# Kernel optimization log

Measured on AMD Instinct MI355X. Metric: run time of the kernel, lower is better.

## Reference

```python
"""Hybrid macaron decoder layer with parallel head groups (Hymba-style integration).

Per layer (pre-RMSNorm everywhere, residual stream shared by all sub-layers):
  x = x + 1/2 * SwiGLU_1(RMSNorm(x))                          # macaron half-step FFN (before mixing)
  h = RMSNorm(x)
  z = h @ W_in   (one combined projection; columns partitioned among head groups)
     -> [u_A | v_A]                 : chunked causal spatial-gating MLP groups (mixer A)
     -> [c_q | c_kv | k_rope]        : multi-head latent attention groups (mixer B)
  y = concat(RMSNorm_g(A(u_A, v_A)), RMSNorm_h(B(c_q, c_kv, k_rope))) @ W_out
  x = x + y
  x = x + 1/2 * SwiGLU_2(RMSNorm(x))                          # macaron half-step FFN (after mixing)

Inputs:  x (BATCH, SEQ, D_MODEL) float32, positions (BATCH, SEQ) int32, per-layer weights
         stacked along a leading DEPTH axis.
Output:  (BATCH, SEQ, D_MODEL) float32.
"""
import jax, jax.numpy as jnp
from jax import lax

D_MODEL = 2048
BATCH = 16
SEQ = 2048
DEPTH = 1

MIX_WIDTH = D_MODEL
GMLP_WIDTH = MIX_WIDTH // 2
GMLP_GROUP_DIM = 128
GMLP_GROUPS = GMLP_WIDTH // GMLP_GROUP_DIM
GMLP_CHUNK = 128
V_HEAD_DIM = 128
MLA_HEADS = (MIX_WIDTH - GMLP_WIDTH) // V_HEAD_DIM
QK_NOPE_DIM = 128
QK_ROPE_DIM = 64
QK_HEAD_DIM = QK_NOPE_DIM + QK_ROPE_DIM
Q_LORA_RANK = 512
KV_LORA_RANK = 512
ROPE_THETA = 10000.0
ATTN_BLOCK = 128
IN_COLS = 2 * GMLP_WIDTH + Q_LORA_RANK + KV_LORA_RANK + QK_ROPE_DIM
D_FF = 5504
EPS = 1e-6


def rmsnorm(x, g):
    """RMS normalisation over the last axis, statistics in float32."""
    x32 = x.astype(jnp.float32)
    y = x32 * lax.rsqrt(jnp.mean(x32 * x32, axis=-1, keepdims=True) + EPS)
    return (y * g.astype(jnp.float32)).astype(x.dtype)


def swiglu(x, w_gate, w_up, w_down):
    return (jax.nn.silu(x @ w_gate) * (x @ w_up)) @ w_down


def rope_tables(positions):
    """positions (B,S) int32 -> cos, sin of shape (B,S,1,QK_ROPE_DIM//2), float32."""
    half = QK_ROPE_DIM // 2
    inv_freq = 1.0 / (ROPE_THETA ** (jnp.arange(half, dtype=jnp.float32) / half))
    ang = positions.astype(jnp.float32)[..., None] * inv_freq
    return jnp.cos(ang)[:, :, None, :], jnp.sin(ang)[:, :, None, :]


def apply_rope(x, cos, sin):
    """Half-split rotary on x (B,S,H,QK_ROPE_DIM)."""
    x1, x2 = jnp.split(x.astype(jnp.float32), 2, axis=-1)
    return jnp.concatenate([x1 * cos - x2 * sin, x2 * cos + x1 * sin], axis=-1).astype(x.dtype)


def gmlp_mixer(z, v_norm_g, w_s, b_s):
    """Chunked causal spatial gating: u * (tril(W_s) v + b) inside each 128-position chunk.
    z: (B,S,2*GMLP_WIDTH); w_s: (G,T,T); b_s: (G,T). Returns (B,S,GMLP_WIDTH)."""
    B, S, _ = z.shape
    z = jax.nn.gelu(z, approximate=False)
    u, v = jnp.split(z, 2, axis=-1)
    v = rmsnorm(v, v_norm_g)
    n_chunks = S // GMLP_CHUNK
    v = v.reshape(B, n_chunks, GMLP_CHUNK, GMLP_GROUPS, GMLP_GROUP_DIM)
    w_causal = jnp.tril(w_s)
    mixed = jnp.einsum('gts,bcsgd->bctgd', w_causal, v) + b_s.T[None, None, :, :, None]
    return u * mixed.reshape(B, S, GMLP_WIDTH)


def mla_mixer(c_q, c_kv, k_rope, cos, sin, q_norm_g, w_q_up, kv_norm_g, w_kv_up,
              q_head_g, k_head_g):
    """Multi-head latent attention with decoupled rotary key and per-head QK RMS-norm.
    c_q (B,S,Q_LORA_RANK), c_kv (B,S,KV_LORA_RANK), k_rope (B,S,QK_ROPE_DIM).
    Returns (B,S,MLA_HEADS,V_HEAD_DIM)."""
    B, S, _ = c_q.shape
    q = (rmsnorm(c_q, q_norm_g) @ w_q_up).reshape(B, S, MLA_HEADS, QK_HEAD_DIM)
    kv = (rmsnorm(c_kv, kv_norm_g) @ w_kv_up).reshape(B, S, MLA_HEADS, QK_NOPE_DIM + V_HEAD_DIM)
    k_nope, v = jnp.split(kv, [QK_NOPE_DIM], axis=-1)
    k_r = jnp.broadcast_to(k_rope[:, :, None, :], (B, S, MLA_HEADS, QK_ROPE_DIM))
    k = jnp.concatenate([k_nope, k_r], axis=-1)
    q = rmsnorm(q, q_head_g)
    k = rmsnorm(k, k_head_g)
    q = jnp.concatenate([q[..., :QK_NOPE_DIM], apply_rope(q[..., QK_NOPE_DIM:], cos, sin)], axis=-1)
    k = jnp.concatenate([k[..., :QK_NOPE_DIM], apply_rope(k[..., QK_NOPE_DIM:], cos, sin)], axis=-1)
    scale = QK_HEAD_DIM ** -0.5
    outs = []
    for i in range(S // ATTN_BLOCK):
        q_blk = q[:, i * ATTN_BLOCK:(i + 1) * ATTN_BLOCK]
        kv_len = (i + 1) * ATTN_BLOCK
        s = jnp.einsum('bqhd,bkhd->bhqk', q_blk, k[:, :kv_len]).astype(jnp.float32) * scale
        q_pos = i * ATTN_BLOCK + jnp.arange(ATTN_BLOCK)
        mask = q_pos[:, None] >= jnp.arange(kv_len)[None, :]
        s = jnp.where(mask[None, None], s, jnp.float32(-1e30))
        p = jax.nn.softmax(s, axis=-1).astype(v.dtype)
        outs.append(jnp.einsum('bhqk,bkhd->bqhd', p, v[:, :kv_len]))
    return jnp.concatenate(outs, axis=1)


def setup_inputs(seed: int = 0) -> dict:
    key = jax.random.key(seed)
    ks = jax.random.split(key, 32)
    f32 = jnp.float32

    def normal(k, shape, scale):
        return jax.random.normal(k, shape, f32) * scale

    def gain(k, shape):
        return 1.0 + 0.05 * jax.random.normal(k, shape, f32)

    L = DEPTH
    x = jax.random.normal(ks[0], (BATCH, SEQ, D_MODEL), f32)
    offsets = jax.random.randint(ks[1], (BATCH, 1), 0, 4096, dtype=jnp.int32)
    positions = (offsets + jnp.arange(SEQ, dtype=jnp.int32)[None, :]).astype(jnp.int32)
    return {
        "x": x,
        "positions": positions,
        "ffn1_norm_g": gain(ks[2], (L, D_MODEL)),
        "ffn1_w_gate": normal(ks[3], (L, D_MODEL, D_FF), D_MODEL ** -0.5),
        "ffn1_w_up": normal(ks[4], (L, D_MODEL, D_FF), D_MODEL ** -0.5),
        "ffn1_w_down": normal(ks[5], (L, D_FF, D_MODEL), D_FF ** -0.5),
        "mix_norm_g": gain(ks[6], (L, D_MODEL)),
        "w_in": normal(ks[7], (L, D_MODEL, IN_COLS), D_MODEL ** -0.5),
        "gmlp_v_norm_g": gain(ks[8], (L, GMLP_WIDTH)),
        "gmlp_w_s": normal(ks[9], (L, GMLP_GROUPS, GMLP_CHUNK, GMLP_CHUNK), 0.5 * GMLP_CHUNK ** -0.5),
        "gmlp_b_s": 1.0 + 0.1 * jax.random.normal(ks[10], (L, GMLP_GROUPS, GMLP_CHUNK), f32),
        "mla_q_norm_g": gain(ks[11], (L, Q_LORA_RANK)),
        "mla_w_q_up": normal(ks[12], (L, Q_LORA_RANK, MLA_HEADS * QK_HEAD_DIM), Q_LORA_RANK ** -0.5),
        "mla_kv_norm_g": gain(ks[13], (L, KV_LORA_RANK)),
        "mla_w_kv_up": normal(ks[14], (L, KV_LORA_RANK, MLA_HEADS * (QK_NOPE_DIM + V_HEAD_DIM)), KV_LORA_RANK ** -0.5),
        "mla_q_head_g": gain(ks[15], (L, QK_HEAD_DIM)),
        "mla_k_head_g": gain(ks[16], (L, QK_HEAD_DIM)),
        "gmlp_out_g": gain(ks[17], (L, GMLP_GROUPS, GMLP_GROUP_DIM)),
        "mla_out_g": gain(ks[18], (L, MLA_HEADS, V_HEAD_DIM)),
        "w_out": normal(ks[19], (L, MIX_WIDTH, D_MODEL), MIX_WIDTH ** -0.5),
        "ffn2_norm_g": gain(ks[20], (L, D_MODEL)),
        "ffn2_w_gate": normal(ks[21], (L, D_MODEL, D_FF), D_MODEL ** -0.5),
        "ffn2_w_up": normal(ks[22], (L, D_MODEL, D_FF), D_MODEL ** -0.5),
        "ffn2_w_down": normal(ks[23], (L, D_FF, D_MODEL), D_FF ** -0.5),
    }


def reference(x, positions, ffn1_norm_g, ffn1_w_gate, ffn1_w_up, ffn1_w_down, mix_norm_g, w_in,
              gmlp_v_norm_g, gmlp_w_s, gmlp_b_s, mla_q_norm_g, mla_w_q_up, mla_kv_norm_g,
              mla_w_kv_up, mla_q_head_g, mla_k_head_g, gmlp_out_g, mla_out_g, w_out,
              ffn2_norm_g, ffn2_w_gate, ffn2_w_up, ffn2_w_down):
    B, S, _ = x.shape
    cos, sin = rope_tables(positions)
    split_pts = [2 * GMLP_WIDTH, 2 * GMLP_WIDTH + Q_LORA_RANK,
                 2 * GMLP_WIDTH + Q_LORA_RANK + KV_LORA_RANK]
    for l in range(DEPTH):
        x = x + 0.5 * swiglu(rmsnorm(x, ffn1_norm_g[l]), ffn1_w_gate[l], ffn1_w_up[l], ffn1_w_down[l])
        h = rmsnorm(x, mix_norm_g[l])
        z = h @ w_in[l]
        z_a, c_q, c_kv, k_rope = jnp.split(z, split_pts, axis=-1)
        y_a = gmlp_mixer(z_a, gmlp_v_norm_g[l], gmlp_w_s[l], gmlp_b_s[l])
        y_a = rmsnorm(y_a.reshape(B, S, GMLP_GROUPS, GMLP_GROUP_DIM), gmlp_out_g[l])
        y_b = mla_mixer(c_q, c_kv, k_rope, cos, sin, mla_q_norm_g[l], mla_w_q_up[l],
                        mla_kv_norm_g[l], mla_w_kv_up[l], mla_q_head_g[l], mla_k_head_g[l])
        y_b = rmsnorm(y_b, mla_out_g[l])
        y = jnp.concatenate([y_a.reshape(B, S, GMLP_WIDTH), y_b.reshape(B, S, MLA_HEADS * V_HEAD_DIM)], axis=-1)
        x = x + y @ w_out[l]
        x = x + 0.5 * swiglu(rmsnorm(x, ffn2_norm_g[l]), ffn2_w_gate[l], ffn2_w_up[l], ffn2_w_down[l])
    return x
```

## Files before the change

kernel.hip:

```cpp
#include <hip/hip_runtime.h>
#include <hip/hip_cooperative_groups.h>
#include <cstdio>
#include <cstdint>
namespace cg = cooperative_groups;

#ifndef MK_MULTI
#define MK_MULTI 0
#endif

constexpr int BATCH = 16, SEQ = 2048, DM = 2048, MTOK = BATCH * SEQ, DFF = 5504, NGU = 2 * DFF;
constexpr int ZLD = 3328;
constexpr int NH = 8, QKD = 192, VD = 128, QW = NH * QKD  ;
constexpr float EPS = 1e-6f;

namespace pg8 {
#define PG8_LAS __attribute__((address_space(3)))
typedef unsigned short bf16_t;
typedef short bf16x8 __attribute__((ext_vector_type(8)));
typedef float f32x4 __attribute__((ext_vector_type(4)));
typedef float f32x2 __attribute__((ext_vector_type(2)));
typedef unsigned u32x4 __attribute__((ext_vector_type(4)));
typedef unsigned u32x2 __attribute__((ext_vector_type(2)));
typedef __bf16 bf16x2_t __attribute__((ext_vector_type(2)));
constexpr int BM = 256, BK = 64, HALF = 128, HTB = HALF * BK * 2  , STAGE_BYTES = 8 * HTB, NXCD = 8, WGM = 8;

__host__ __device__ __forceinline__ int lds_byte(int r, int c) { const int st = (r >> 4) * 2 + (c >> 5), rr = r & 15, cc = c & 31, ob = rr * 64 + cc * 2; return st * 1024 + (ob ^ (((ob >> 9) & 1) << 5)); }
__host__ __device__ __forceinline__ void stage_rc(int b, int& R, int& C) { const int st = b / 1024, sb = b % 1024, swz = sb ^ (((sb >> 9) & 1) << 5); R = (st >> 1) * 16 + swz / 64; C = (st & 1) * 32 + (swz % 64) / 2; }
__host__ __device__ __forceinline__ int perm32(int rho) { const int n = rho >> 4, i = rho & 15; return 8 * (i >> 2) + 4 * n + (i & 3); }

struct Unit { int pm, pn; };
struct Gemm { const bf16_t* A; const bf16_t* Bt; int M, N, K, lda, ldb; };

struct StaticOrder {
    int nM, nN, nwg, G, c;
    __host__ __device__ void init(int M, int N, int G_, int c_) { nM = M / BM; nN = N / BM; nwg = nM * nN; G = G_; c = c_; }
    __host__ __device__ bool next(int i, Unit& u) const {
        const long L = (long)i * G + c; if (L >= nwg) return false;
        int wgid = (int)L; { const int q = nwg / NXCD, r = nwg % NXCD, xcd = wgid % NXCD, off = wgid / NXCD; wgid = (xcd < r ? xcd * (q + 1) : r * (q + 1) + (xcd - r) * q) + off; }
        const int nig = WGM * nN, gid = wgid / nig, fm = gid * WGM, gsz = (nM - fm) < WGM ? (nM - fm) : WGM;
        u.pm = fm + ((wgid % nig) % gsz); u.pn = (wgid % nig) / gsz; return true;
    }
};

__device__ __forceinline__ unsigned cvt_pk_bf16(float lo, float hi) { f32x2 v = {lo, hi}; bf16x2_t b = __builtin_convertvector(v, bf16x2_t); return __builtin_bit_cast(unsigned, b); }
__device__ __forceinline__ f32x2 gelu_pk(f32x2 v) {
    const f32x2 av = __builtin_elementwise_abs(v), d = av * 0.2316418882f + 1.0f;
    f32x2 t; t.x = __builtin_amdgcn_rcpf(d.x); t.y = __builtin_amdgcn_rcpf(d.y);
    f32x2 q = t * 0.5307027145f + (-0.7265760135f); q = q * t + 0.7107068705f; q = q * t + (-0.142248368f); q = q * t + 0.127414796f; q = q * t;
    const f32x2 s = (v * v) * (-0.72134752044f);
    f32x2 e; e.x = __builtin_amdgcn_exp2f(s.x); e.y = __builtin_amdgcn_exp2f(s.y);
    const f32x2 m = v * (q * e), r = v - m;
    f32x2 o; o.x = v.x < 0.f ? m.x : r.x; o.y = v.y < 0.f ? m.y : r.y; return o;
}
__device__ __forceinline__ f32x4 gelu4(f32x4 v) { f32x2 a = gelu_pk((f32x2){v[0], v[1]}), b = gelu_pk((f32x2){v[2], v[3]}); return (f32x4){a.x, a.y, b.x, b.y}; }
__device__ __forceinline__ float silu_mul(float g, float u) { return g * u * __builtin_amdgcn_rcpf(1.0f + __builtin_amdgcn_exp2f(-1.4426950408889634f * g)); }

struct Epi {
    int mode; bf16_t* O; int ldc; const float* base; float* out; float alpha; const float* rs; float rs_invn; bf16_t* xb; float* ss_out;
    __device__ __forceinline__ void operator()(const f32x4 (&acc)[2][2][4][2], const Unit& u, int wr, int wc, int fr, int fq) const {
        const int row0 = u.pm * BM + wr * 64 + fr;
#ifdef FORCE_MODE
        const int mode = FORCE_MODE;
#endif
        if (mode == 3) {
            const int col0 = u.pn * BM + wc * 32 + 4 * fq;
#pragma unroll
            for (int ai = 0; ai < 2; ++ai)
#pragma unroll
                for (int m = 0; m < 4; ++m) { const int row = row0 + ai * HALF + m * 16; const size_t off = (size_t)row * ldc + col0; float ssr = 0.f;
#pragma unroll
                    for (int bj = 0; bj < 2; ++bj)
#pragma unroll
                        for (int n = 0; n < 2; ++n) { const f32x4 bs = *(const f32x4*)(base + off + bj * HALF + n * 16); const f32x4 o = bs + acc[ai][bj][m][n] * alpha; *(f32x4*)(out + off + bj * HALF + n * 16) = o;
                            if (xb) { ssr += (o[0] * o[0] + o[1] * o[1]) + (o[2] * o[2] + o[3] * o[3]); u32x2 w; w.x = cvt_pk_bf16(o[0], o[1]); w.y = cvt_pk_bf16(o[2], o[3]); *(u32x2*)(xb + off + bj * HALF + n * 16) = w; } }
                    if (xb) { ssr += __shfl_xor(ssr, 16); ssr += __shfl_xor(ssr, 32); if (fq == 0) atomicAdd(ss_out + row, ssr); }
                    if (m & 1) asm volatile("" ::: "memory"); }
            return;
        }
        f32x4 cs[2][2];
#pragma unroll
        for (int bj = 0; bj < 2; ++bj)
#pragma unroll
            for (int n = 0; n < 2; ++n) cs[bj][n] = (f32x4){1.f, 1.f, 1.f, 1.f};
        if (mode == 4) {
            const int c0 = u.pn * BM + wc * 32 + 8 * fq;
#pragma unroll
            for (int bj = 0; bj < 2; ++bj)
#pragma unroll
                for (int n = 0; n < 2; ++n) { const f32x4 s = *(const f32x4*)(rs + c0 + bj * HALF + 4 * n);
#pragma unroll
                    for (int i = 0; i < 4; ++i) cs[bj][n][i] = __builtin_amdgcn_rsqf(s[i] * rs_invn + 1e-6f); }
        }
        const bool rowscale = (rs != nullptr) && (mode != 4);
        const bool act = (mode == 1) && (u.pn < 8), stat = (mode == 1) && (u.pn >= 4) && (u.pn < 12);
        float* ssp = ss_out + (u.pn < 8 ? 0 : (u.pn < 10 ? 32768 : 65536));
        const int col0 = (mode == 2 ? u.pn * HALF : u.pn * BM) + wc * 32 + 8 * fq;
#pragma unroll
        for (int ai = 0; ai < 2; ++ai)
#pragma unroll
            for (int m = 0; m < 4; ++m) { const int row = row0 + ai * HALF + m * 16; bf16_t* rowp = O + (size_t)row * ldc + col0;
                float r = 1.0f; if (rowscale) r = __builtin_amdgcn_rsqf(rs[row] * rs_invn + 1e-6f);
                if (mode == 2) {
                    const f32x4 g0 = acc[ai][0][m][0] * r, g1 = acc[ai][0][m][1] * r, u0 = acc[ai][1][m][0] * r, u1 = acc[ai][1][m][1] * r;
                    u32x4 w; w.x = cvt_pk_bf16(silu_mul(g0[0], u0[0]), silu_mul(g0[1], u0[1])); w.y = cvt_pk_bf16(silu_mul(g0[2], u0[2]), silu_mul(g0[3], u0[3]));
                    w.z = cvt_pk_bf16(silu_mul(g1[0], u1[0]), silu_mul(g1[1], u1[1])); w.w = cvt_pk_bf16(silu_mul(g1[2], u1[2]), silu_mul(g1[3], u1[3]));
                    *(u32x4*)rowp = w;
                } else {
                    float ssr = 0.f;
#pragma unroll
                    for (int bj = 0; bj < 2; ++bj) { f32x4 v0 = acc[ai][bj][m][0] * cs[bj][0] * r, v1 = acc[ai][bj][m][1] * cs[bj][1] * r;
                        if (act) { v0 = gelu4(v0); v1 = gelu4(v1); }
                        ssr += (v0[0] * v0[0] + v0[1] * v0[1]) + (v0[2] * v0[2] + v0[3] * v0[3]) + (v1[0] * v1[0] + v1[1] * v1[1]) + (v1[2] * v1[2] + v1[3] * v1[3]);
                        u32x4 w; w.x = cvt_pk_bf16(v0[0], v0[1]); w.y = cvt_pk_bf16(v0[2], v0[3]); w.z = cvt_pk_bf16(v1[0], v1[1]); w.w = cvt_pk_bf16(v1[2], v1[3]);
                        *(u32x4*)(rowp + bj * HALF) = w; }
                    if (stat) { ssr += __shfl_xor(ssr, 16); ssr += __shfl_xor(ssr, 32); if (fq == 0) atomicAdd(ssp + row, ssr); }
                }
            }
    }
};

__device__ __forceinline__ void gemm_phase(PG8_LAS unsigned char* lds, const Gemm g, const StaticOrder& S, const Epi& E, const int tid) {
    const int wid = __builtin_amdgcn_readfirstlane(tid >> 6), lane = tid & 63, wr = wid >> 2, wc = wid & 3, fr = lane & 15, fq = lane >> 4;
    const int K = g.K, nt = K / BK; const bool perm = (E.mode != 3);
    unsigned voffA[2], voffB[2];
#pragma unroll
    for (int i = 0; i < 2; ++i) { int R, C; stage_rc(tid * 16 + i * 8192, R, C); const int Rb = perm ? ((R & ~31) + perm32(R & 31)) : R;
        voffA[i] = (unsigned)(R * g.lda + C) * 2u; voffB[i] = (unsigned)(Rb * g.ldb + C) * 2u; }
    const size_t kstep = (size_t)(BK * 2);
    const size_t hstepA = (size_t)HALF * g.lda * 2, hstepB = (size_t)HALF * g.ldb * 2;
    const size_t tstepA = 2 * hstepA, tstepB = 2 * hstepB;
    const unsigned ldsw = (unsigned)wid * 1024u;
    const int aoff = lds_byte(wr * 64 + fr, fq * 8), boff = lds_byte(wc * 32 + fr, fq * 8);
#define PG8_SA(b, h) (((b) * 2 + (h)) * HTB)
#define PG8_SB(b, h) ((4 + (b) * 2 + (h)) * HTB)
#define PG8_STAGE(bufoff, gbase, voff) do { _Pragma("unroll") for (int _i = 0; _i < 2; ++_i) \
        __builtin_amdgcn_global_load_lds((const unsigned*)((const char*)(gbase) + (voff)[_i]), (PG8_LAS unsigned*)(lds + (bufoff) + ldsw + _i * 8192), 16, 0, 0); } while (0)
#define PG8_LDA(dst, b, h) do { _Pragma("unroll") for (int m = 0; m < 4; ++m) _Pragma("unroll") for (int k = 0; k < 2; ++k) dst[m][k] = *(const PG8_LAS bf16x8*)(lds + PG8_SA(b, h) + aoff + m * 2048 + k * 1024); } while (0)
#define PG8_LDB(dst, b, h) do { _Pragma("unroll") for (int n = 0; n < 2; ++n) _Pragma("unroll") for (int k = 0; k < 2; ++k) dst[n][k] = *(const PG8_LAS bf16x8*)(lds + PG8_SB(b, h) + boff + n * 2048 + k * 1024); } while (0)
#define PG8_MMA(ai, bj, At, Bt) do { __builtin_amdgcn_s_setprio(1); _Pragma("unroll") for (int m = 0; m < 4; ++m) _Pragma("unroll") for (int n = 0; n < 2; ++n) _Pragma("unroll") for (int k = 0; k < 2; ++k) \
        acc[ai][bj][m][n] = __builtin_amdgcn_mfma_f32_16x16x32_bf16(Bt[n][k], At[m][k], acc[ai][bj][m][n], 0, 0, 0); __builtin_amdgcn_s_setprio(0); } while (0)
#define PG8_WAIT_V(n) asm volatile("s_waitcnt vmcnt(" #n ")" ::: "memory")
#define PG8_WAIT_L(n) asm volatile("s_waitcnt lgkmcnt(" #n ")" ::: "memory")
#define PG8_BAR __builtin_amdgcn_s_barrier()
#define PG8_SCHED __builtin_amdgcn_sched_barrier(0)
    Unit cur, nxt; int ui = 0;
    if (!S.next(0, cur)) return;
    f32x4 acc[2][2][4][2];
#pragma unroll
    for (int a = 0; a < 2; ++a)
#pragma unroll
        for (int b = 0; b < 2; ++b)
#pragma unroll
            for (int m = 0; m < 4; ++m)
#pragma unroll
                for (int n = 0; n < 2; ++n) acc[a][b][m][n] = (f32x4){0.f, 0.f, 0.f, 0.f};
    bf16x8 At[4][2], B0[2][2], B1[2][2];
    const char* cA = (const char*)g.A + (size_t)cur.pm * tstepA; const char* cB = (const char*)g.Bt + (size_t)cur.pn * tstepB;
    PG8_STAGE(PG8_SB(0, 0), cB, voffB); PG8_STAGE(PG8_SB(0, 1), cB + hstepB, voffB); PG8_STAGE(PG8_SA(0, 0), cA, voffA); PG8_STAGE(PG8_SA(0, 1), cA + hstepA, voffA);
    if (wr == 1) PG8_BAR;
    PG8_WAIT_V(2); PG8_BAR;
    PG8_STAGE(PG8_SB(1, 0), cB + kstep, voffB); PG8_STAGE(PG8_SA(1, 0), cA + kstep, voffA); PG8_STAGE(PG8_SB(1, 1), cB + hstepB + kstep, voffB);
    PG8_WAIT_V(6); PG8_BAR;
    for (;;) {
        const bool has_next = S.next(ui + 1, nxt);
        const char* nA = has_next ? (const char*)g.A + (size_t)nxt.pm * tstepA : cA; const char* nB = has_next ? (const char*)g.Bt + (size_t)nxt.pn * tstepB : cB;
        for (int t = 0; t < nt; t += 2) {
            const bool last = (t == nt - 2);
            const char* a1 = cA + (size_t)(t + 1) * kstep;
            const char* a2 = last ? nA : cA + (size_t)(t + 2) * kstep; const char* b2 = last ? nB : cB + (size_t)(t + 2) * kstep;
            const char* a3 = a2 + kstep; const char* b3 = b2 + kstep;
            PG8_LDB(B0, 0, 0); PG8_LDB(B1, 0, 1); PG8_SCHED; PG8_LDA(At, 0, 0); PG8_STAGE(PG8_SA(1, 1), a1 + hstepA, voffA);
            PG8_WAIT_V(8); PG8_WAIT_L(0); PG8_BAR; PG8_MMA(0, 0, At, B0); PG8_MMA(0, 1, At, B1); PG8_BAR; PG8_SCHED;
            PG8_LDA(At, 0, 1); PG8_STAGE(PG8_SB(0, 0), b2, voffB); PG8_STAGE(PG8_SB(0, 1), b2 + hstepB, voffB); PG8_STAGE(PG8_SA(0, 0), a2, voffA);
            PG8_WAIT_V(8); PG8_WAIT_L(0); PG8_BAR; PG8_MMA(1, 0, At, B0); PG8_MMA(1, 1, At, B1); PG8_BAR; PG8_SCHED;
            PG8_LDB(B0, 1, 0); PG8_LDB(B1, 1, 1); PG8_SCHED; PG8_LDA(At, 1, 0); PG8_STAGE(PG8_SA(0, 1), a2 + hstepA, voffA);
            PG8_WAIT_V(8); PG8_WAIT_L(0); PG8_BAR; PG8_MMA(0, 0, At, B0); PG8_MMA(0, 1, At, B1); PG8_BAR; PG8_SCHED;
            PG8_LDA(At, 1, 1); PG8_STAGE(PG8_SB(1, 0), b3, voffB); PG8_STAGE(PG8_SB(1, 1), b3 + hstepB, voffB); PG8_STAGE(PG8_SA(1, 0), a3, voffA);
            PG8_WAIT_V(8); PG8_WAIT_L(0); PG8_BAR; PG8_MMA(1, 0, At, B0); PG8_MMA(1, 1, At, B1); PG8_BAR; PG8_SCHED;
        }
        if (wr == 0) PG8_BAR;
        E(acc, cur, wr, wc, fr, fq);
        if (!has_next) break;
#pragma unroll
        for (int a = 0; a < 2; ++a)
#pragma unroll
            for (int b = 0; b < 2; ++b)
#pragma unroll
                for (int m = 0; m < 4; ++m)
#pragma unroll
                    for (int n = 0; n < 2; ++n) acc[a][b][m][n] = (f32x4){0.f, 0.f, 0.f, 0.f};
        cur = nxt; cA = nA; cB = nB; ++ui;
        if (wr == 1) PG8_BAR;
    }
    PG8_WAIT_V(0);
    PG8_BAR;
#undef PG8_SA
#undef PG8_SB
#undef PG8_STAGE
#undef PG8_LDA
#undef PG8_LDB
#undef PG8_MMA
#undef PG8_WAIT_V
#undef PG8_WAIT_L
#undef PG8_BAR
#undef PG8_SCHED
}
}

#define LAS __attribute__((address_space(3)))
typedef unsigned short bf16;
typedef float f32x4 __attribute__((ext_vector_type(4)));
typedef float f32x16 __attribute__((ext_vector_type(16)));
typedef short bf16x8 __attribute__((ext_vector_type(8)));
typedef unsigned u32x4 __attribute__((ext_vector_type(4)));
typedef unsigned u32x2 __attribute__((ext_vector_type(2)));
using pg8::cvt_pk_bf16;
__device__ __forceinline__ float bf_lo(unsigned u) { return __uint_as_float(u << 16); }
__device__ __forceinline__ float bf_hi(unsigned u) { return __uint_as_float(u & 0xffff0000u); }
__device__ __forceinline__ float wave_sum(float v) {
#pragma unroll
    for (int o = 1; o < 64; o <<= 1) v += __shfl_xor(v, o);
    return v;
}

constexpr size_t MiB = 1u << 20;
constexpr size_t WS_WGU1 = 2 * MiB, WS_WD1 = 46 * MiB, WS_WGU2 = 68 * MiB, WS_WD2 = 112 * MiB, WS_WIN = 134 * MiB, WS_WQ = 147 * MiB + MiB / 2, WS_WK = 149 * MiB, WS_WV = 150 * MiB, WS_WOUT = 151 * MiB;
constexpr size_t WS_SS = 0;
constexpr size_t WS_XB2 = 632 * MiB;
constexpr size_t WS_XN = 160 * MiB;
constexpr size_t WS_Y = WS_XN;
constexpr size_t WS_H = 288 * MiB;
constexpr size_t WS_Z = 288 * MiB;
constexpr size_t WS_QRAW = 496 * MiB;
constexpr size_t WS_KRAW = 632 * MiB;
constexpr size_t WS_VT = 696 * MiB;
constexpr size_t WS_Q = 760 * MiB;
constexpr size_t WS_K = 856 * MiB;
constexpr size_t WS_END = 952 * MiB;
static_assert(WS_WGU1 + (size_t)NGU * DM * 2 <= WS_WD1 && WS_WD1 + (size_t)DM * DFF * 2 <= WS_WGU2 && WS_WGU2 + (size_t)NGU * DM * 2 <= WS_WD2 && WS_WD2 + (size_t)DM * DFF * 2 <= WS_WIN, "ws map 1");
static_assert(WS_WIN + (size_t)ZLD * DM * 2 <= WS_WQ && WS_WQ + (size_t)QW * 512 * 2 <= WS_WK && WS_WK + 1024 * 512 * 2 <= WS_WV && WS_WV + 1024 * 512 * 2 <= WS_WOUT && WS_WOUT + (size_t)DM * DM * 2 <= WS_XN, "ws map 2");
static_assert(WS_XN + (size_t)MTOK * DM * 2 <= WS_H && WS_H + (size_t)MTOK * DFF * 2 <= WS_KRAW && WS_Z + (size_t)MTOK * ZLD * 2 <= WS_QRAW && WS_QRAW + (size_t)MTOK * QW * 2 <= WS_KRAW, "ws map 3");
static_assert(WS_KRAW + (size_t)MTOK * 1024 * 2 <= WS_VT && WS_VT + (size_t)MTOK * 1024 * 2 <= WS_Q && WS_Q + (size_t)MTOK * QW * 2 <= WS_K && WS_K + (size_t)MTOK * QW * 2 <= WS_END, "ws map 4");

__device__ __forceinline__ unsigned f2bf(float f) { unsigned u = __builtin_bit_cast(unsigned, f); return (u + 0x7fffu + ((u >> 16) & 1u)) >> 16; }
__device__ __forceinline__ unsigned pk2(float lo, float hi) { return f2bf(lo) | (f2bf(hi) << 16); }
__device__ __forceinline__ void transpose_item(const float* W, int N, bf16* dst  , int K, int k0, int n0, LAS float* scr, int lane, const float* gk  ) {
    float wv[32];
#pragma unroll
    for (int i = 0; i < 32; ++i) { const int kk = 2 * i + (lane >> 5); wv[i] = W[(size_t)(k0 + kk) * N + n0 + (lane & 31)]; }
    if (gk) {
#pragma unroll
        for (int i = 0; i < 32; ++i) wv[i] *= gk[k0 + 2 * i + (lane >> 5)];
    }
#pragma unroll
    for (int i = 0; i < 32; ++i) { const int kk = 2 * i + (lane >> 5); scr[kk * 33 + (lane & 31)] = wv[i]; }
    asm volatile("s_waitcnt lgkmcnt(0)" ::: "memory");
    const int c = lane & 7;
#pragma unroll
    for (int j = 0; j < 4; ++j) { const int n = (lane >> 3) + 8 * j; const LAS float* s = scr + (8 * c) * 33 + n;
        u32x4 o; o.x = pk2(s[0 * 33], s[1 * 33]); o.y = pk2(s[2 * 33], s[3 * 33]); o.z = pk2(s[4 * 33], s[5 * 33]); o.w = pk2(s[6 * 33], s[7 * 33]);
        *(u32x4*)(dst + (size_t)n * K + k0 + 8 * c) = o; }
    asm volatile("s_waitcnt lgkmcnt(0)" ::: "memory");
}
__device__ __forceinline__ void rms_row_to_bf16(const float* xrow, const float* g, bf16* orow, int lane) {
    const f32x4* xr = (const f32x4*)xrow + lane; const f32x4* gr = (const f32x4*)g + lane;
    f32x4 v[8]; float s = 0.f;
#pragma unroll
    for (int j = 0; j < 8; ++j) { v[j] = xr[64 * j]; s += (v[j].x * v[j].x + v[j].y * v[j].y) + (v[j].z * v[j].z + v[j].w * v[j].w); }
    const float r = 1.0f / sqrtf(wave_sum(s) * (1.0f / DM) + EPS);
    u32x2* o8 = (u32x2*)orow + lane;
#pragma unroll
    for (int j = 0; j < 8; ++j) { const f32x4 gg = gr[64 * j]; u32x2 w; w.x = cvt_pk_bf16(v[j].x * r * gg.x, v[j].y * r * gg.y); w.y = cvt_pk_bf16(v[j].z * r * gg.z, v[j].w * r * gg.w); o8[64 * j] = w; }
}

__device__ __forceinline__ void p0_weights(LAS unsigned char* lds, unsigned char* ws, const float* wg1, const float* wu1, const float* wd1, const float* wg2, const float* wu2, const float* wd2,
                                           const float* win, const float* wq, const float* wkv, const float* wout, const float* g_mix, const float* g_ffn2, const float* g_q, const float* g_kv, int gw, int NGW, int wave, int lane) {
    LAS float* scr = (LAS float*)(lds + wave * 8448);
    constexpr int I_F = (DM / 64) * (DFF / 32);
    constexpr int I_IN = (DM / 64) * (3136 / 32), I_Q = (512 / 64) * (QW / 32), I_KV = (512 / 64) * (2048 / 32), I_O = (DM / 64) * (DM / 32);
// ... 120 lines not shown
    for (int t = 0; t < NT; ++t) {
        const unsigned bo = (t & 1) * STAGE;
        const bool more = (t + 1 < NT);
        if (more) {
#pragma unroll
            for (int i = 0; i < 3; ++i) kr[i] = *(const u32x4*)(ksrc + (size_t)(t + 1) * 64 * QW + i * 64);
#pragma unroll
            for (int i = 0; i < 2; ++i) vr[i] = *(const u32x4*)(vsrc + (t + 1) * 64 + i * 32);
        }
        if (t <= my_last) {
            f32x16 s0, s1;
#pragma unroll
            for (int r = 0; r < 16; ++r) { s0[r] = 0.f; s1[r] = 0.f; }
#pragma unroll
            for (int dk = 0; dk < 12; ++dk) {
                const bf16x8 k0 = *(const LAS bf16x8*)(lds + bo + koff + dk * 32), k1 = *(const LAS bf16x8*)(lds + bo + koff + 32 * KP + dk * 32);
                s0 = MFMA32(k0, qf[dk], s0); s1 = MFMA32(k1, qf[dk], s1);
            }
            if (t >= 4 * qb) {
                const int kb0 = 64 * t + 8 * hi;
#pragma unroll
                for (int r = 0; r < 16; ++r) { const int key = kb0 + 16 * (r >> 3) + (r & 7); if (key > qrow) s0[r] = -1e30f; if (key + 32 > qrow) s1[r] = -1e30f; }
            }
            float mx = s0[0];
#pragma unroll
            for (int r = 1; r < 16; ++r) mx = fmaxf(mx, s0[r]);
#pragma unroll
            for (int r = 0; r < 16; ++r) mx = fmaxf(mx, s1[r]);
            mx = fmaxf(mx, __shfl_xor(mx, 32));
            const float m_new = fmaxf(m_run, mx), alpha = __builtin_amdgcn_exp2f(m_run - m_new);
            m_run = m_new;
            float ls = 0.f;
#pragma unroll
            for (int r = 0; r < 16; ++r) { s0[r] = __builtin_amdgcn_exp2f(s0[r] - m_new); s1[r] = __builtin_amdgcn_exp2f(s1[r] - m_new); ls += s0[r] + s1[r]; }
            l_run = l_run * alpha + ls;
#pragma unroll
            for (int d = 0; d < 4; ++d)
#pragma unroll
                for (int r = 0; r < 16; ++r) o[d][r] *= alpha;
            u32x4 pw[4];
#pragma unroll
            for (int c = 0; c < 2; ++c) {
                pw[c] = (u32x4){cvt_pk_bf16(s0[8 * c], s0[8 * c + 1]), cvt_pk_bf16(s0[8 * c + 2], s0[8 * c + 3]), cvt_pk_bf16(s0[8 * c + 4], s0[8 * c + 5]), cvt_pk_bf16(s0[8 * c + 6], s0[8 * c + 7])};
                pw[2 + c] = (u32x4){cvt_pk_bf16(s1[8 * c], s1[8 * c + 1]), cvt_pk_bf16(s1[8 * c + 2], s1[8 * c + 3]), cvt_pk_bf16(s1[8 * c + 4], s1[8 * c + 5]), cvt_pk_bf16(s1[8 * c + 6], s1[8 * c + 7])};
            }
#pragma unroll
            for (int kc = 0; kc < 4; ++kc) {
                const bf16x8 pf = __builtin_bit_cast(bf16x8, pw[kc]);
#pragma unroll
                for (int d = 0; d < 4; ++d) { const bf16x8 vf = *(const LAS bf16x8*)(lds + bo + voff + d * 32 * VP + kc * 32); o[d] = MFMA32(vf, pf, o[d]); }
            }
        }
        if (more) {
            const unsigned nb = ((t + 1) & 1) * STAGE;
#pragma unroll
            for (int i = 0; i < 3; ++i) *(LAS u32x4*)(lds + nb + kdst + i * 128) = kr[i];
#pragma unroll
            for (int i = 0; i < 2; ++i) *(LAS u32x4*)(lds + nb + vdst + i * 64) = vr[i];
        }
        __syncthreads();
    }
    const float l = l_run + __shfl_xor(l_run, 32), inv = 1.0f / l;
    float ss = 0.f;
#pragma unroll
    for (int d = 0; d < 4; ++d)
#pragma unroll
        for (int r = 0; r < 16; ++r) { o[d][r] *= inv; ss += o[d][r] * o[d][r]; }
    ss += __shfl_xor(ss, 32);
    const float rn = 1.0f / sqrtf(ss * (1.0f / VD) + EPS);
    bf16* yp = Y + (tok0 + qrow) * DM + 1024 + h * VD + 4 * hi; const float* gp = gout + h * VD + 4 * hi;
#pragma unroll
    for (int d = 0; d < 4; ++d)
#pragma unroll
        for (int r4 = 0; r4 < 4; ++r4) { const f32x4 g = *(const f32x4*)(gp + 32 * d + 8 * r4); u32x2 w;
            w.x = cvt_pk_bf16(o[d][4 * r4] * rn * g.x, o[d][4 * r4 + 1] * rn * g.y); w.y = cvt_pk_bf16(o[d][4 * r4 + 2] * rn * g.z, o[d][4 * r4 + 3] * rn * g.w);
            *(u32x2*)(yp + 32 * d + 8 * r4) = w; }
}
}

namespace gm {
constexpr int WP = 272;
constexpr int WBYTES = 128 * WP;
__device__ __forceinline__ void gmlp_phase(LAS unsigned char* lds, const bf16* Z, const float* w_s, const float* b_s, const float* gout, const float* ssv, const float* gv, bf16* Y, int vcu, int G, const int tid) {
    const int lane = tid & 63, l16 = lane & 15, q4 = lane >> 4; const int wid = __builtin_amdgcn_readfirstlane(tid >> 6);
    int gcur = -1;
    for (int un = vcu; un < 2048; un += G) {
        const int g = un & 7, bc = un >> 3;
        const size_t tok0 = (size_t)bc * 128;
        __syncthreads();
        if (g != gcur) {
            gcur = g;
#pragma unroll
            for (int i = 0; i < 8; ++i) { const int p = tid + 512 * i, t = p >> 5, s = (p & 31) * 4; const f32x4 w = *(const f32x4*)(w_s + (size_t)g * 16384 + t * 128 + s);
                u32x2 o; o.x = cvt_pk_bf16(s <= t ? w.x : 0.f, s + 1 <= t ? w.y : 0.f); o.y = cvt_pk_bf16(s + 2 <= t ? w.z : 0.f, s + 3 <= t ? w.w : 0.f);
                *(LAS u32x2*)(lds + t * WP + s * 2) = o; }
        }
#pragma unroll
        for (int i = 0; i < 4; ++i) { const int p = tid + 512 * i, s = p >> 4, seg = p & 15; const u32x4 v = *(const u32x4*)(Z + (tok0 + s) * ZLD + 1024 + g * 128 + seg * 8);
            const float rv = __builtin_amdgcn_rsqf(ssv[tok0 + s] * (1.0f / 1024.0f) + EPS); const f32x4 g0 = *(const f32x4*)(gv + g * 128 + seg * 8), g1 = *(const f32x4*)(gv + g * 128 + seg * 8 + 4);
            LAS unsigned short* dst = (LAS unsigned short*)(lds + WBYTES + (seg * 8) * WP + s * 2);
            const unsigned w0 = cvt_pk_bf16(bf_lo(v.x) * rv * g0.x, bf_hi(v.x) * rv * g0.y), w1 = cvt_pk_bf16(bf_lo(v.y) * rv * g0.z, bf_hi(v.y) * rv * g0.w);
            const unsigned w2 = cvt_pk_bf16(bf_lo(v.z) * rv * g1.x, bf_hi(v.z) * rv * g1.y), w3 = cvt_pk_bf16(bf_lo(v.w) * rv * g1.z, bf_hi(v.w) * rv * g1.w);
            dst[0 * (WP / 2)] = (unsigned short)(w0 & 0xffffu); dst[1 * (WP / 2)] = (unsigned short)(w0 >> 16); dst[2 * (WP / 2)] = (unsigned short)(w1 & 0xffffu); dst[3 * (WP / 2)] = (unsigned short)(w1 >> 16);
            dst[4 * (WP / 2)] = (unsigned short)(w2 & 0xffffu); dst[5 * (WP / 2)] = (unsigned short)(w2 >> 16); dst[6 * (WP / 2)] = (unsigned short)(w3 & 0xffffu); dst[7 * (WP / 2)] = (unsigned short)(w3 >> 16); }
        __syncthreads();
        pg8::f32x4 acc[8];
#pragma unroll
        for (int d = 0; d < 8; ++d) acc[d] = (pg8::f32x4){0.f, 0.f, 0.f, 0.f};
        const int nsb = (wid >> 1) + 1;
        for (int sb = 0; sb < nsb; ++sb) {
            const bf16x8 wf = *(const LAS bf16x8*)(lds + (16 * wid + l16) * WP + sb * 64 + q4 * 16);
#pragma unroll
            for (int d = 0; d < 8; ++d) { const bf16x8 vf = *(const LAS bf16x8*)(lds + WBYTES + (16 * d + l16) * WP + sb * 64 + q4 * 16); acc[d] = __builtin_amdgcn_mfma_f32_16x16x32_bf16(vf, wf, acc[d], 0, 0, 0); }
        }
        const int t = 16 * wid + l16; const float bs = b_s[g * 128 + t];
        const bf16* up = Z + (tok0 + t) * ZLD + g * 128 + 4 * q4;
        float ss = 0.f;
#pragma unroll
        for (int d = 0; d < 8; ++d) { const u32x2 uu = *(const u32x2*)(up + 16 * d);
            acc[d][0] = bf_lo(uu.x) * (acc[d][0] + bs); acc[d][1] = bf_hi(uu.x) * (acc[d][1] + bs); acc[d][2] = bf_lo(uu.y) * (acc[d][2] + bs); acc[d][3] = bf_hi(uu.y) * (acc[d][3] + bs);
            ss += (acc[d][0] * acc[d][0] + acc[d][1] * acc[d][1]) + (acc[d][2] * acc[d][2] + acc[d][3] * acc[d][3]); }
        ss += __shfl_xor(ss, 16); ss += __shfl_xor(ss, 32);
        const float rn = 1.0f / sqrtf(ss * (1.0f / 128.0f) + EPS);
        bf16* yp = Y + (tok0 + t) * DM + g * 128 + 4 * q4; const float* gp = gout + g * 128 + 4 * q4;
#pragma unroll
        for (int d = 0; d < 8; ++d) { const f32x4 gg = *(const f32x4*)(gp + 16 * d); u32x2 w; w.x = cvt_pk_bf16(acc[d][0] * rn * gg.x, acc[d][1] * rn * gg.y); w.y = cvt_pk_bf16(acc[d][2] * rn * gg.z, acc[d][3] * rn * gg.w);
            *(u32x2*)(yp + 16 * d) = w; }
    }
}
}

constexpr int LDS_BYTES = 147456;
constexpr int NPHASE = 10;
#ifndef DUP_MASK
#define DUP_MASK 0
#endif
struct Args { const float* in[24]; float* out; unsigned char* ws; int ph_lo, ph_hi; };

__global__ void __launch_bounds__(512, 2) fwd_megakernel(Args a) {
    extern __shared__ __attribute__((aligned(16))) unsigned char lds_raw[];
    LAS unsigned char* lds = (LAS unsigned char*)lds_raw;
    cg::grid_group grid = cg::this_grid();
    const int G = gridDim.x, bx = blockIdx.x; const int vcu = (G % 8 == 0) ? (bx % 8) * (G / 8) + bx / 8 : bx;
    const int NGW = G * 8;
    for (int ph = a.ph_lo; ph < a.ph_hi; ++ph) {
    int rep = 0;
phase_again:
    int tid = threadIdx.x; asm volatile("" : "+v"(tid));
    unsigned char* ws = a.ws; asm volatile("" : "+s"(ws)); float* out = a.out; asm volatile("" : "+s"(out));
    const int lane = tid & 63, wave = __builtin_amdgcn_readfirstlane(tid >> 6), gw = vcu * 8 + wave;
    bf16* XN = (bf16*)(ws + WS_XN); bf16* Yb = (bf16*)(ws + WS_Y); bf16* H = (bf16*)(ws + WS_H); bf16* Z = (bf16*)(ws + WS_Z);
    bf16* QRAW = (bf16*)(ws + WS_QRAW); bf16* KRAW = (bf16*)(ws + WS_KRAW); bf16* VT = (bf16*)(ws + WS_VT); bf16* Qb = (bf16*)(ws + WS_Q); bf16* Kb = (bf16*)(ws + WS_K);
        const bool is_gemm = (ph == 1 || ph == 2 || ph == 3 || ph == 4 || ph == 7 || ph == 8 || ph == 9);
        float* SS = (float*)(ws + WS_SS);
        if (is_gemm) {
            const int nsub = (ph == 4) ? 3 : 1;
            for (int sub = 0; sub < nsub; ++sub) {
                pg8::Gemm g; pg8::Epi E; E.mode = 0; E.O = nullptr; E.ldc = 0; E.base = nullptr; E.out = nullptr; E.alpha = 0.f; E.rs = nullptr; E.rs_invn = 1.0f / DM; E.xb = nullptr; E.ss_out = nullptr;
                if (ph == 1) { g = pg8::Gemm{XN, (const bf16*)(ws + WS_WGU1), MTOK, NGU, DM, DM, DM}; E.mode = 2; E.O = H; E.ldc = DFF; }
                else if (ph == 8) { g = pg8::Gemm{(const bf16*)(ws + WS_XB2), (const bf16*)(ws + WS_WGU2), MTOK, NGU, DM, DM, DM}; E.mode = 2; E.O = H; E.ldc = DFF; E.rs = SS + MTOK; }
                else if (ph == 2) { g = pg8::Gemm{H, (const bf16*)(ws + WS_WD1), MTOK, DM, DFF, DFF, DFF}; E.mode = 3; E.base = a.in[0]; E.out = out; E.ldc = DM; E.alpha = 0.5f; E.xb = XN; E.ss_out = SS; }
                else if (ph == 9) { g = pg8::Gemm{H, (const bf16*)(ws + WS_WD2), MTOK, DM, DFF, DFF, DFF}; E.mode = 3; E.base = out; E.out = out; E.ldc = DM; E.alpha = 0.5f; }
                else if (ph == 3) { g = pg8::Gemm{XN, (const bf16*)(ws + WS_WIN), MTOK, ZLD, DM, DM, DM}; E.mode = 1; E.O = Z; E.ldc = ZLD; E.rs = SS; E.ss_out = SS + 2 * MTOK; }
                else if (ph == 7) { g = pg8::Gemm{Yb, (const bf16*)(ws + WS_WOUT), MTOK, DM, DM, DM, DM}; E.mode = 3; E.base = out; E.out = out; E.ldc = DM; E.alpha = 1.0f; E.xb = (bf16*)(ws + WS_XB2); E.ss_out = SS + MTOK; }
                else if (sub == 0) { g = pg8::Gemm{Z + 2048, (const bf16*)(ws + WS_WQ), MTOK, QW, 512, ZLD, 512}; E.O = QRAW; E.ldc = QW; E.rs = SS + 3 * MTOK; E.rs_invn = 1.0f / 512.0f; }
                else if (sub == 1) { g = pg8::Gemm{Z + 2560, (const bf16*)(ws + WS_WK), MTOK, 1024, 512, ZLD, 512}; E.O = KRAW; E.ldc = 1024; E.rs = SS + 4 * MTOK; E.rs_invn = 1.0f / 512.0f; }
                else { g = pg8::Gemm{(const bf16*)(ws + WS_WV), Z + 2560, 1024, MTOK, 512, 512, ZLD}; E.mode = 4; E.O = VT; E.ldc = MTOK; E.rs = SS + 4 * MTOK; E.rs_invn = 1.0f / 512.0f; }
                pg8::StaticOrder S; S.init(g.M, g.N, G, bx);
#ifndef NO_GEMM
                pg8::gemm_phase(lds, g, S, E, tid);
#endif
            }
#ifndef NO_GM
            if (ph == 4) gm::gmlp_phase(lds, Z, a.in[9], a.in[10], a.in[17], SS + 2 * MTOK, a.in[8], Yb, vcu, G, tid);
#endif
        } else if (ph == 0) {
            p0_weights(lds, ws, a.in[3], a.in[4], a.in[5], a.in[21], a.in[22], a.in[23], a.in[7], a.in[12], a.in[14], a.in[19], a.in[6], a.in[20], a.in[11], a.in[13], gw, NGW, wave, lane);
            for (int m = gw; m < MTOK; m += NGW) rms_row_to_bf16(a.in[0] + (size_t)m * DM, a.in[2], XN + (size_t)m * DM, lane);
        } else if (ph == 5) {
            for (int m = gw; m < MTOK; m += NGW) qk_token(m, (const int*)a.in[1], QRAW, KRAW, Z, a.in[15], a.in[16], Qb, Kb, lane);
        } else if (ph == 6) {
            for (int v = vcu; v < 256; v += G) { const int bh = v >> 1, s0 = (v & 1) * 2;
#pragma unroll 1
                for (int i = 0; i < 4; ++i) { const int qb = (i == 0) ? 7 - s0 : (i == 1) ? s0 : (i == 2) ? 6 - s0 : s0 + 1;
#ifndef NO_ATT
                    att::attn_unit(lds, Qb, Kb, VT, Yb, a.in[18], bh >> 3, bh & 7, qb, tid);
#endif
                } }
        }
        if (ph + 1 < a.ph_hi) grid.sync();
#if DUP_MASK
        if (((DUP_MASK >> ph) & 1) && rep == 0) { rep = 1; if (ph + 1 >= a.ph_hi) grid.sync(); goto phase_again; }
#endif
    }
}

extern "C" void kernel_launch(void* const* d_in, const int* in_sizes, int n_in, void* d_out, int out_size, void* d_ws, size_t ws_size, hipStream_t stream) {
    static int grid = 0;
    if (grid == 0) {
        if (n_in != 24 || out_size != MTOK * DM || ws_size < WS_END) { fprintf(stderr, "kernel_launch: unexpected problem (n_in %d, out %d, ws %zu); nothing launched\n", n_in, out_size, ws_size); grid = -1; return; }
        int dev = 0, cus = 0, per_cu = 0;
        if (hipGetDevice(&dev) != hipSuccess || hipDeviceGetAttribute(&cus, hipDeviceAttributeMultiprocessorCount, dev) != hipSuccess) { grid = -1; return; }
        if (hipFuncSetAttribute((const void*)fwd_megakernel, hipFuncAttributeMaxDynamicSharedMemorySize, LDS_BYTES) != hipSuccess) { fprintf(stderr, "kernel_launch: hipFuncSetAttribute failed\n"); grid = -1; return; }
        if (hipOccupancyMaxActiveBlocksPerMultiprocessor(&per_cu, (const void*)fwd_megakernel, 512, LDS_BYTES) != hipSuccess || per_cu < 1) { fprintf(stderr, "kernel_launch: occupancy query says %d\n", per_cu); per_cu = 1; }
        (void)hipGetLastError();
        grid = cus * per_cu;
        if (grid % 8 != 0 || grid > 2048) grid = cus;
    }
    if (grid < 0) return;
    Args a{};
    for (int i = 0; i < 24; ++i) a.in[i] = (const float*)d_in[i];
    a.out = (float*)d_out; a.ws = (unsigned char*)d_ws;
#if MK_MULTI
    for (int ph = 0; ph < NPHASE; ++ph) { a.ph_lo = ph; a.ph_hi = ph + 1; hipLaunchKernelGGL(fwd_megakernel, dim3(grid), dim3(512), LDS_BYTES, stream, a); }
#else
    a.ph_lo = 0; a.ph_hi = NPHASE;
    void* args[] = {&a};
    hipError_t e = hipLaunchCooperativeKernel((const void*)fwd_megakernel, dim3(grid), dim3(512), args, LDS_BYTES, stream);
    if (e != hipSuccess) fprintf(stderr, "kernel_launch: cooperative launch failed: %s (grid %d)\n", hipGetErrorString(e), grid);
#endif
}
```

Before: 5.591 ms.

## Keep residual stream in bf16 between phases and retune down-proj tile grouping

```diff
diff --git a/kernel.hip b/kernel.hip
--- a/kernel.hip
+++ b/kernel.hip
@@ -32,12 +32,12 @@
 struct Gemm { const bf16_t* A; const bf16_t* Bt; int M, N, K, lda, ldb; };
 
 struct StaticOrder {
-    int nM, nN, nwg, G, c;
-    __host__ __device__ void init(int M, int N, int G_, int c_) { nM = M / BM; nN = N / BM; nwg = nM * nN; G = G_; c = c_; }
+    int nM, nN, nwg, G, c, wgm;
+    __host__ __device__ void init(int M, int N, int G_, int c_, int wgm_) { nM = M / BM; nN = N / BM; nwg = nM * nN; G = G_; c = c_; wgm = wgm_; }
     __host__ __device__ bool next(int i, Unit& u) const {
         const long L = (long)i * G + c; if (L >= nwg) return false;
         int wgid = (int)L; { const int q = nwg / NXCD, r = nwg % NXCD, xcd = wgid % NXCD, off = wgid / NXCD; wgid = (xcd < r ? xcd * (q + 1) : r * (q + 1) + (xcd - r) * q) + off; }
-        const int nig = WGM * nN, gid = wgid / nig, fm = gid * WGM, gsz = (nM - fm) < WGM ? (nM - fm) : WGM;
+        const int nig = wgm * nN, gid = wgid / nig, fm = gid * wgm, gsz = (nM - fm) < wgm ? (nM - fm) : wgm;
         u.pm = fm + ((wgid % nig) % gsz); u.pn = (wgid % nig) / gsz; return true;
     }
 };
@@ -56,25 +56,30 @@
 __device__ __forceinline__ float silu_mul(float g, float u) { return g * u * __builtin_amdgcn_rcpf(1.0f + __builtin_amdgcn_exp2f(-1.4426950408889634f * g)); }
 
 struct Epi {
-    int mode; bf16_t* O; int ldc; const float* base; float* out; float alpha; const float* rs; float rs_invn; bf16_t* xb; float* ss_out;
+    int mode; bf16_t* O; int ldc; const float* base; const bf16_t* base_bf; float* out; float alpha; const float* rs; float rs_invn; bf16_t* xb; float* ss_out;
     __device__ __forceinline__ void operator()(const f32x4 (&acc)[2][2][4][2], const Unit& u, int wr, int wc, int fr, int fq) const {
         const int row0 = u.pm * BM + wr * 64 + fr;
 #ifdef FORCE_MODE
         const int mode = FORCE_MODE;
 #endif
         if (mode == 3) {
-            const int col0 = u.pn * BM + wc * 32 + 4 * fq;
+            const int col0 = u.pn * BM + wc * 32 + 8 * fq;
 #pragma unroll
             for (int ai = 0; ai < 2; ++ai)
 #pragma unroll
                 for (int m = 0; m < 4; ++m) { const int row = row0 + ai * HALF + m * 16; const size_t off = (size_t)row * ldc + col0; float ssr = 0.f;
 #pragma unroll
-                    for (int bj = 0; bj < 2; ++bj)
-#pragma unroll
-                        for (int n = 0; n < 2; ++n) { const f32x4 bs = *(const f32x4*)(base + off + bj * HALF + n * 16); const f32x4 o = bs + acc[ai][bj][m][n] * alpha; *(f32x4*)(out + off + bj * HALF + n * 16) = o;
-                            if (xb) { ssr += (o[0] * o[0] + o[1] * o[1]) + (o[2] * o[2] + o[3] * o[3]); u32x2 w; w.x = cvt_pk_bf16(o[0], o[1]); w.y = cvt_pk_bf16(o[2], o[3]); *(u32x2*)(xb + off + bj * HALF + n * 16) = w; } }
+                    for (int bj = 0; bj < 2; ++bj) { f32x4 b0, b1;
+                        if (base_bf) { const u32x4 t = *(const u32x4*)(base_bf + off + bj * HALF);
+                            b0 = (f32x4){__uint_as_float(t.x << 16), __uint_as_float(t.x & 0xffff0000u), __uint_as_float(t.y << 16), __uint_as_float(t.y & 0xffff0000u)};
+                            b1 = (f32x4){__uint_as_float(t.z << 16), __uint_as_float(t.z & 0xffff0000u), __uint_as_float(t.w << 16), __uint_as_float(t.w & 0xffff0000u)}; }
+                        else { b0 = *(const f32x4*)(base + off + bj * HALF); b1 = *(const f32x4*)(base + off + bj * HALF + 4); }
+                        const f32x4 o0 = b0 + acc[ai][bj][m][0] * alpha, o1 = b1 + acc[ai][bj][m][1] * alpha;
+                        if (out) { *(f32x4*)(out + off + bj * HALF) = o0; *(f32x4*)(out + off + bj * HALF + 4) = o1; }
+                        if (xb) { ssr += (o0[0] * o0[0] + o0[1] * o0[1]) + (o0[2] * o0[2] + o0[3] * o0[3]) + (o1[0] * o1[0] + o1[1] * o1[1]) + (o1[2] * o1[2] + o1[3] * o1[3]);
+                            u32x4 w; w.x = cvt_pk_bf16(o0[0], o0[1]); w.y = cvt_pk_bf16(o0[2], o0[3]); w.z = cvt_pk_bf16(o1[0], o1[1]); w.w = cvt_pk_bf16(o1[2], o1[3]); *(u32x4*)(xb + off + bj * HALF) = w; } }
                     if (xb) { ssr += __shfl_xor(ssr, 16); ssr += __shfl_xor(ssr, 32); if (fq == 0) atomicAdd(ss_out + row, ssr); }
-                    if (m & 1) asm volatile("" ::: "memory"); }
+                    if (m == 3) asm volatile("" ::: "memory"); }
             return;
         }
         f32x4 cs[2][2];
@@ -121,10 +126,10 @@
 
 __device__ __forceinline__ void gemm_phase(PG8_LAS unsigned char* lds, const Gemm g, const StaticOrder& S, const Epi& E, const int tid) {
     const int wid = __builtin_amdgcn_readfirstlane(tid >> 6), lane = tid & 63, wr = wid >> 2, wc = wid & 3, fr = lane & 15, fq = lane >> 4;
-    const int K = g.K, nt = K / BK; const bool perm = (E.mode != 3);
+    const int K = g.K, nt = K / BK;
     unsigned voffA[2], voffB[2];
 #pragma unroll
-    for (int i = 0; i < 2; ++i) { int R, C; stage_rc(tid * 16 + i * 8192, R, C); const int Rb = perm ? ((R & ~31) + perm32(R & 31)) : R;
+    for (int i = 0; i < 2; ++i) { int R, C; stage_rc(tid * 16 + i * 8192, R, C); const int Rb = (R & ~31) + perm32(R & 31);
         voffA[i] = (unsigned)(R * g.lda + C) * 2u; voffB[i] = (unsigned)(Rb * g.ldb + C) * 2u; }
     const size_t kstep = (size_t)(BK * 2);
     const size_t hstepA = (size_t)HALF * g.lda * 2, hstepB = (size_t)HALF * g.ldb * 2;
@@ -551,21 +556,21 @@
     bf16* XN = (bf16*)(ws + WS_XN); bf16* Yb = (bf16*)(ws + WS_Y); bf16* H = (bf16*)(ws + WS_H); bf16* Z = (bf16*)(ws + WS_Z);
     bf16* QRAW = (bf16*)(ws + WS_QRAW); bf16* KRAW = (bf16*)(ws + WS_KRAW); bf16* VT = (bf16*)(ws + WS_VT); bf16* Qb = (bf16*)(ws + WS_Q); bf16* Kb = (bf16*)(ws + WS_K);
         const bool is_gemm = (ph == 1 || ph == 2 || ph == 3 || ph == 4 || ph == 7 || ph == 8 || ph == 9);
-        float* SS = (float*)(ws + WS_SS);
+        float* SS = (float*)(ws + WS_SS); bf16* XB1 = (bf16*)out;
         if (is_gemm) {
             const int nsub = (ph == 4) ? 3 : 1;
             for (int sub = 0; sub < nsub; ++sub) {
-                pg8::Gemm g; pg8::Epi E; E.mode = 0; E.O = nullptr; E.ldc = 0; E.base = nullptr; E.out = nullptr; E.alpha = 0.f; E.rs = nullptr; E.rs_invn = 1.0f / DM; E.xb = nullptr; E.ss_out = nullptr;
+                pg8::Gemm g; pg8::Epi E; E.mode = 0; E.O = nullptr; E.ldc = 0; E.base = nullptr; E.base_bf = nullptr; E.out = nullptr; E.alpha = 0.f; E.rs = nullptr; E.rs_invn = 1.0f / DM; E.xb = nullptr; E.ss_out = nullptr;
                 if (ph == 1) { g = pg8::Gemm{XN, (const bf16*)(ws + WS_WGU1), MTOK, NGU, DM, DM, DM}; E.mode = 2; E.O = H; E.ldc = DFF; }
                 else if (ph == 8) { g = pg8::Gemm{(const bf16*)(ws + WS_XB2), (const bf16*)(ws + WS_WGU2), MTOK, NGU, DM, DM, DM}; E.mode = 2; E.O = H; E.ldc = DFF; E.rs = SS + MTOK; }
-                else if (ph == 2) { g = pg8::Gemm{H, (const bf16*)(ws + WS_WD1), MTOK, DM, DFF, DFF, DFF}; E.mode = 3; E.base = a.in[0]; E.out = out; E.ldc = DM; E.alpha = 0.5f; E.xb = XN; E.ss_out = SS; }
-                else if (ph == 9) { g = pg8::Gemm{H, (const bf16*)(ws + WS_WD2), MTOK, DM, DFF, DFF, DFF}; E.mode = 3; E.base = out; E.out = out; E.ldc = DM; E.alpha = 0.5f; }
-                else if (ph == 3) { g = pg8::Gemm{XN, (const bf16*)(ws + WS_WIN), MTOK, ZLD, DM, DM, DM}; E.mode = 1; E.O = Z; E.ldc = ZLD; E.rs = SS; E.ss_out = SS + 2 * MTOK; }
-                else if (ph == 7) { g = pg8::Gemm{Yb, (const bf16*)(ws + WS_WOUT), MTOK, DM, DM, DM, DM}; E.mode = 3; E.base = out; E.out = out; E.ldc = DM; E.alpha = 1.0f; E.xb = (bf16*)(ws + WS_XB2); E.ss_out = SS + MTOK; }
+                else if (ph == 2) { g = pg8::Gemm{H, (const bf16*)(ws + WS_WD1), MTOK, DM, DFF, DFF, DFF}; E.mode = 3; E.base = a.in[0]; E.ldc = DM; E.alpha = 0.5f; E.xb = XB1; E.ss_out = SS; }
+                else if (ph == 9) { g = pg8::Gemm{H, (const bf16*)(ws + WS_WD2), MTOK, DM, DFF, DFF, DFF}; E.mode = 3; E.base_bf = (const bf16*)(ws + WS_XB2); E.out = out; E.ldc = DM; E.alpha = 0.5f; }
+                else if (ph == 3) { g = pg8::Gemm{XB1, (const bf16*)(ws + WS_WIN), MTOK, ZLD, DM, DM, DM}; E.mode = 1; E.O = Z; E.ldc = ZLD; E.rs = SS; E.ss_out = SS + 2 * MTOK; }
+                else if (ph == 7) { g = pg8::Gemm{Yb, (const bf16*)(ws + WS_WOUT), MTOK, DM, DM, DM, DM}; E.mode = 3; E.base_bf = XB1; E.ldc = DM; E.alpha = 1.0f; E.xb = (bf16*)(ws + WS_XB2); E.ss_out = SS + MTOK; }
                 else if (sub == 0) { g = pg8::Gemm{Z + 2048, (const bf16*)(ws + WS_WQ), MTOK, QW, 512, ZLD, 512}; E.O = QRAW; E.ldc = QW; E.rs = SS + 3 * MTOK; E.rs_invn = 1.0f / 512.0f; }
                 else if (sub == 1) { g = pg8::Gemm{Z + 2560, (const bf16*)(ws + WS_WK), MTOK, 1024, 512, ZLD, 512}; E.O = KRAW; E.ldc = 1024; E.rs = SS + 4 * MTOK; E.rs_invn = 1.0f / 512.0f; }
                 else { g = pg8::Gemm{(const bf16*)(ws + WS_WV), Z + 2560, 1024, MTOK, 512, 512, ZLD}; E.mode = 4; E.O = VT; E.ldc = MTOK; E.rs = SS + 4 * MTOK; E.rs_invn = 1.0f / 512.0f; }
-                pg8::StaticOrder S; S.init(g.M, g.N, G, bx);
+                pg8::StaticOrder S; S.init(g.M, g.N, G, bx, (ph == 2 || ph == 7 || ph == 9) ? 4 : 8);
 #ifndef NO_GEMM
                 pg8::gemm_phase(lds, g, S, E, tid);
 #endif
```

New measurement: 5.320 ms. 4.8% less time.
